# Kernel optimization log

Measured on AMD Instinct MI355X. Metric: run time of the kernel, lower is better.

## Reference

```python
"""Two-layer hybrid streaming-encoder trunk with parallel head groups per layer.

Each layer: pre-RMSNorm -> ONE combined input projection whose columns are split
into a chunked-band relative-bias attention group (8 heads x 64, QK-norm) and a
chunked gMLP spatial-gating group (8 channel groups x 64) -> per-group output
RMSNorm -> concatenation -> ONE output projection -> residual; then pre-RMSNorm
SwiGLU FFN -> residual. All mixing is chunk-causal with CHUNK = 64 frames.

Inputs:  x (BATCH, SEQ, D_MODEL) float32 plus per-layer parameters stacked on a
         leading DEPTH axis.
Output:  (BATCH, SEQ, D_MODEL)
"""
import jax, jax.numpy as jnp
from jax import lax

D_MODEL = 1024
BATCH = 8
SEQ = 2048
DEPTH = 2

CHUNK = 64
MIX_WIDTH = D_MODEL
ATT_HEADS = 8
HEAD_DIM = 64
ATT_WIDTH = ATT_HEADS * HEAD_DIM
LEFT_CHUNKS = 8
BAND = (LEFT_CHUNKS + 1) * CHUNK
MAX_REL = 2 * CHUNK
GMLP_WIDTH = MIX_WIDTH - ATT_WIDTH
GMLP_GROUPS = 8
GMLP_GROUP_DIM = GMLP_WIDTH // GMLP_GROUPS
GMLP_BLOCK = 128
D_FF = ((8 * D_MODEL // 3 + 255) // 256) * 256
IN_WIDTH = 3 * ATT_WIDTH + 2 * GMLP_WIDTH
EPS = 1e-6
NEG_INF = -1e30


def rmsnorm(x, g):
    x32 = x.astype(jnp.float32)
    y = x32 * lax.rsqrt(jnp.mean(x32 * x32, axis=-1, keepdims=True) + EPS)
    return (y * g.astype(jnp.float32)).astype(x.dtype)


def band_attention(q, k, v, q_g, k_g, rel_table):
    """Chunked attention: each chunk of CHUNK queries attends to its own chunk and
    the LEFT_CHUNKS previous chunks. q,k,v: (B, S, ATT_WIDTH). rel_table: (H, 2*MAX_REL+1)."""
    B, S, _ = q.shape
    nc = S // CHUNK
    shp = (B, nc, CHUNK, ATT_HEADS, HEAD_DIM)
    q = rmsnorm(q.reshape(shp), q_g)
    k = rmsnorm(k.reshape(shp), k_g)
    v = v.reshape(shp)
    pad = ((0, 0), (LEFT_CHUNKS, 0), (0, 0), (0, 0), (0, 0))
    kp = jnp.pad(k, pad)
    vp = jnp.pad(v, pad)
    k_band = jnp.concatenate([kp[:, j:j + nc] for j in range(LEFT_CHUNKS + 1)], axis=2)
    v_band = jnp.concatenate([vp[:, j:j + nc] for j in range(LEFT_CHUNKS + 1)], axis=2)
    scores = jnp.einsum('bnqhd,bnkhd->bhnqk', q, k_band).astype(jnp.float32) * (HEAD_DIM ** -0.5)
    q_pos = LEFT_CHUNKS * CHUNK + jnp.arange(CHUNK)[:, None]
    k_pos = jnp.arange(BAND)[None, :]
    rel_idx = jnp.clip(q_pos - k_pos, -MAX_REL, MAX_REL) + MAX_REL
    bias = rel_table[:, rel_idx].astype(jnp.float32)
    scores = scores + bias[None, :, None, :, :]
    key_chunk = jnp.arange(nc)[:, None] - LEFT_CHUNKS + (jnp.arange(BAND) // CHUNK)[None, :]
    valid = key_chunk >= 0
    scores = jnp.where(valid[None, None, :, None, :], scores, NEG_INF)
    p = jax.nn.softmax(scores, axis=-1).astype(v.dtype)
    out = jnp.einsum('bhnqk,bnkhd->bnqhd', p, v_band)
    return out.reshape(B, S, ATT_WIDTH)


def spatial_gating(u, vg, norm_g, w_s, b_s):
    """gMLP spatial gating unit over blocks of GMLP_BLOCK positions, per channel group.
    u, vg: (B, S, GMLP_WIDTH); w_s: (G, T, T); b_s: (G, T)."""
    B, S, _ = u.shape
    nb = S // GMLP_BLOCK
    u = jax.nn.gelu(u)
    vg = rmsnorm(jax.nn.gelu(vg), norm_g)
    vg = vg.reshape(B, nb, GMLP_BLOCK, GMLP_GROUPS, GMLP_GROUP_DIM)
    t = jnp.arange(GMLP_BLOCK)
    mask = (t[:, None] // CHUNK) >= (t[None, :] // CHUNK)
    w = jnp.where(mask[None], w_s, jnp.zeros_like(w_s))
    mixed = jnp.einsum('gts,bnsgc->bntgc', w, vg) + b_s.T[None, None, :, :, None]
    return u * mixed.reshape(B, S, GMLP_WIDTH)


def setup_inputs(seed: int = 0) -> dict:
    key = jax.random.key(seed)
    ks = jax.random.split(key, 16)
    f32 = jnp.float32
    nrm = lambda k, shp, s: jax.random.normal(k, shp, f32) * s
    return {
        "x": nrm(ks[0], (BATCH, SEQ, D_MODEL), 1.0),
        "mix_norm_g": 1.0 + nrm(ks[1], (DEPTH, D_MODEL), 0.02),
        "w_in": nrm(ks[2], (DEPTH, D_MODEL, IN_WIDTH), D_MODEL ** -0.5),
        "q_norm_g": 1.0 + nrm(ks[3], (DEPTH, HEAD_DIM), 0.02),
        "k_norm_g": 1.0 + nrm(ks[4], (DEPTH, HEAD_DIM), 0.02),
        "rel_bias": nrm(ks[5], (DEPTH, ATT_HEADS, 2 * MAX_REL + 1), 0.1),
        "sgu_norm_g": 1.0 + nrm(ks[6], (DEPTH, GMLP_WIDTH), 0.02),
        "w_spatial": nrm(ks[7], (DEPTH, GMLP_GROUPS, GMLP_BLOCK, GMLP_BLOCK), 0.5 * GMLP_BLOCK ** -0.5),
        "b_spatial": 1.0 + nrm(ks[8], (DEPTH, GMLP_GROUPS, GMLP_BLOCK), 0.01),
        "att_out_norm_g": 1.0 + nrm(ks[9], (DEPTH, ATT_WIDTH), 0.02),
        "gmlp_out_norm_g": 1.0 + nrm(ks[10], (DEPTH, GMLP_WIDTH), 0.02),
        "w_out": nrm(ks[11], (DEPTH, MIX_WIDTH, D_MODEL), MIX_WIDTH ** -0.5),
        "ffn_norm_g": 1.0 + nrm(ks[12], (DEPTH, D_MODEL), 0.02),
        "w_ffn_in": nrm(ks[13], (DEPTH, D_MODEL, 2 * D_FF), D_MODEL ** -0.5),
        "w_ffn_out": nrm(ks[14], (DEPTH, D_FF, D_MODEL), D_FF ** -0.5),
    }


def reference(x, mix_norm_g, w_in, q_norm_g, k_norm_g, rel_bias, sgu_norm_g, w_spatial,
              b_spatial, att_out_norm_g, gmlp_out_norm_g, w_out, ffn_norm_g, w_ffn_in,
              w_ffn_out):
    split_pts = [ATT_WIDTH, 2 * ATT_WIDTH, 3 * ATT_WIDTH, 3 * ATT_WIDTH + GMLP_WIDTH]
    for l in range(DEPTH):
        h = rmsnorm(x, mix_norm_g[l])
        proj = jnp.einsum('bsd,de->bse', h, w_in[l])
        q, k, v, u, vg = jnp.split(proj, split_pts, axis=-1)
        a = band_attention(q, k, v, q_norm_g[l], k_norm_g[l], rel_bias[l])
        g = spatial_gating(u, vg, sgu_norm_g[l], w_spatial[l], b_spatial[l])
        mix = jnp.concatenate([rmsnorm(a, att_out_norm_g[l]),
                               rmsnorm(g, gmlp_out_norm_g[l])], axis=-1)
        x = x + jnp.einsum('bse,ed->bsd', mix, w_out[l])
        h = rmsnorm(x, ffn_norm_g[l])
        gate, up = jnp.split(jnp.einsum('bsd,df->bsf', h, w_ffn_in[l]), 2, axis=-1)
        x = x + jnp.einsum('bsf,fd->bsd', jax.nn.silu(gate) * up, w_ffn_out[l])
    return x
```

## Files before the change

kernel.hip:

```cpp
#include <hip/hip_runtime.h>
#include <hip/hip_cooperative_groups.h>
#include <cstdio>
#include <cstdint>
namespace cg = cooperative_groups;
namespace pg8 {
#define PG8_LAS __attribute__((address_space(3)))
typedef unsigned short bf16_t;
typedef short bf16x8 __attribute__((ext_vector_type(8)));
typedef float f32x4 __attribute__((ext_vector_type(4)));
typedef unsigned u32x4 __attribute__((ext_vector_type(4)));
constexpr int BM = 256, BK = 64, HALF = 128, HTB = HALF * BK * 2  , STAGE_BYTES = 8 * HTB, NXCD = 8, WGM = 8;

__host__ __device__ __forceinline__ int lds_byte(int r, int c) { const int st = (r >> 4) * 2 + (c >> 5), rr = r & 15, cc = c & 31, ob = rr * 64 + cc * 2; return st * 1024 + (ob ^ (((ob >> 9) & 1) << 5)); }
__host__ __device__ __forceinline__ void stage_rc(int b, int& R, int& C) { const int st = b / 1024, sb = b % 1024, swz = sb ^ (((sb >> 9) & 1) << 5); R = (st >> 1) * 16 + swz / 64; C = (st & 1) * 32 + (swz % 64) / 2; }
__host__ __device__ __forceinline__ int perm32(int rho) { const int n = rho >> 4, i = rho & 15; return 8 * (i >> 2) + 4 * n + (i & 3); }

struct Unit { int pm, pn; };
struct Gemm { const bf16_t* A; const bf16_t* Bt; int M, N, K; };

struct StaticOrder {
    int nM, nN, nwg, G, c;
    __host__ __device__ void init(int M, int N, int G_, int c_) { nM = M / BM; nN = N / BM; nwg = nM * nN; G = G_; c = c_; }
    __host__ __device__ bool next(int i, Unit& u) const {
        const long L = (long)i * G + c; if (L >= nwg) return false;
// ... 339 lines not shown
    return b;
}
__device__ __forceinline__ void xcd_barrier_complete(unsigned* bar, unsigned x, unsigned& nloc, unsigned& nx) {
    const unsigned G = gridDim.x * gridDim.y * gridDim.z;
    unsigned sum, cnt, mine, sp = 0u;
    for (;;) {
        sum = 0u; cnt = 0u; mine = 0u;
#pragma unroll
        for (unsigned j = 0; j < 16; ++j) { const unsigned c = xb_ld(&bar[XB_XCNT(j)]); sum += c; cnt += (c > 0u) ? 1u : 0u; mine = (j == x) ? c : mine; }
        if (sum == G) break;
        __builtin_amdgcn_s_sleep(1);
        if ((++sp & 255u) == 0u) { if (xb_ld(&bar[XB_TMO])) break; if (sp > XB_SPIN_CAP) { atomicAdd(&bar[XB_TMO], 1u); break; } }
    }
    nloc = mine > 0u ? mine : 1u; nx = cnt > 0u ? cnt : 1u;
}

__device__ __forceinline__ void xcd_barrier(const XcdBarrier& b) {
    asm volatile("s_waitcnt vmcnt(0)" ::: "memory");
    __syncthreads();
    if (threadIdx.x == 0) {
        unsigned* bar = b.bar;
        __builtin_amdgcn_s_waitcnt(0);
        unsigned nloc = b.st[0], nx = b.st[1];
        if (nloc == 0u) { xcd_barrier_complete(bar, b.x, nloc, nx); b.st[0] = nloc; b.st[1] = nx; }
        const unsigned old = xb_add(&bar[XB_XSUB(b.x)], 1u);
        const unsigned gen = old / nloc;
        if (old + 1u == (gen + 1u) * nloc) {
            __builtin_amdgcn_fence(__ATOMIC_RELEASE, "agent");
            asm volatile("s_waitcnt vmcnt(0)" ::: "memory");
            const unsigned og = xb_add(&bar[XB_TOP], 1u);
            const unsigned tg = og / nx;
            if (og + 1u == (tg + 1u) * nx) xb_add(&bar[XB_TOPGEN], 1u);
            else XB_SPIN(xb_ld(&bar[XB_TOPGEN]) == tg, bar);
            __builtin_amdgcn_fence(__ATOMIC_ACQUIRE, "agent");
            xb_add(&bar[XB_XGEN(b.x)], 1u);
            asm volatile("s_waitcnt vmcnt(0)" ::: "memory");
        } else {
            XB_SPIN(xb_ld(&bar[XB_XGEN(b.x)]) == gen, bar);
            __builtin_amdgcn_fence(__ATOMIC_ACQUIRE, "agent");
            asm volatile("s_waitcnt vmcnt(0)" ::: "memory");
        }
    }
    __syncthreads();
}

#define GRID_BAR() do { XcdBarrier bar_; bar_.bar = (unsigned*)(kargs_ws() + WS_BAR); bar_.x = xb_xcc_id(); bar_.st = (volatile LAS unsigned*)(lds + MISC_OFF); xcd_barrier(bar_); } while (0)
struct Args { const float* in[15]; float* out; unsigned char* ws; };
typedef const __attribute__((address_space(4))) Args CArgs;
__device__ __forceinline__ CArgs* kargs();
__device__ __forceinline__ unsigned char* kargs_ws();
__device__ __forceinline__ CArgs* kargs() { CArgs* p = (CArgs*)__builtin_amdgcn_kernarg_segment_ptr(); asm volatile("" : "+s"(p)); return p; }
__device__ __forceinline__ unsigned char* kargs_ws() { return kargs()->ws; }

__device__ __forceinline__ void prologue(CArgs* a, LAS unsigned char* lds, int wave, int lane) {
    LAS unsigned char* scr = lds + wave * 16384;
    const int gw = blockIdx.x * NWAVES + wave, NGW = gridDim.x * NWAVES;
    constexpr int I_IN = (DM / 64) * (NIN / 64), I_OUT = (DM / 64) * (DM / 64), I_FIN = (DM / 64) * (NFF2 / 64), I_FOUT = (DFF / 64) * (DM / 64);
    constexpr int I_LAYER = I_IN + I_OUT + I_FIN + I_FOUT;
    for (int it = gw; it < DEPTH * I_LAYER; it += NGW) {
        const int l = it / I_LAYER; int r = it % I_LAYER;
        unsigned char* wb = a->ws + WS_W0 + (size_t)l * WS_WSTRIDE;
        if (r < I_IN) { const int nblk = NIN / 64, kb = r / nblk, nb = r % nblk;
            p0_transpose_item(a->in[2] + (size_t)l * DM * NIN, DM, NIN, (bf16*)(wb + WOFF_IN), 64 * kb, 64 * nb, map_in(64 * nb), map_in(64 * nb + 32), a->in[1] + l * DM, scr, lane); continue; } r -= I_IN;
        if (r < I_OUT) { const int nblk = DM / 64, kb = r / nblk, nb = r % nblk;
            p0_transpose_item(a->in[11] + (size_t)l * DM * DM, DM, DM, (bf16*)(wb + WOFF_OUT), 64 * kb, 64 * nb, 64 * nb, 64 * nb + 32, nullptr, scr, lane); continue; } r -= I_OUT;
        if (r < I_FIN) { const int nblk = NFF2 / 64, kb = r / nblk, nb = r % nblk;
            p0_transpose_item(a->in[13] + (size_t)l * DM * NFF2, DM, NFF2, (bf16*)(wb + WOFF_FIN), 64 * kb, 64 * nb, map_fin(64 * nb), map_fin(64 * nb + 32), a->in[12] + l * DM, scr, lane); continue; } r -= I_FIN;
        { const int nblk = DM / 64, kb = r / nblk, nb = r % nblk;
            p0_transpose_item(a->in[14] + (size_t)l * DFF * DM, DFF, DM, (bf16*)(wb + WOFF_FOUT), 64 * kb, 64 * nb, 64 * nb, 64 * nb + 32, nullptr, scr, lane); }
    }
    float* rowss = (float*)(a->ws + WS_ROWSS); bf16* xb = (bf16*)(a->ws + WS_XB);
    for (int m = gw; m < M; m += NGW) {
        const f32x4* xr = (const f32x4*)(a->in[0] + (size_t)m * DM) + lane;
        unsigned long long* o8 = (unsigned long long*)(xb + (size_t)m * DM) + lane;
        float s = 0.f;
#pragma unroll
        for (int j = 0; j < 4; ++j) { const f32x4 v = xr[64 * j]; s += (v.x * v.x + v.y * v.y) + (v.z * v.z + v.w * v.w);
            o8[64 * j] = (unsigned long long)pk2(v.x, v.y) | ((unsigned long long)pk2(v.z, v.w) << 32); }
        s = wave_sum(s);
        if (lane < 16) rowss[(size_t)m * 16 + lane] = lane == 0 ? s : 0.f;
    }
    { const float* wsp = a->in[7]; bf16* o = (bf16*)(a->ws + WS_WSP); const int gt = blockIdx.x * 512 + threadIdx.x, NT = gridDim.x * 512;
      for (int i = gt; i < DEPTH * 8 * 128 * 128; i += NT) { const int s = i & 127, t = (i >> 7) & 127; o[i] = (bf16)(((t >> 6) >= (s >> 6)) ? f2bf(wsp[i]) : 0u); } }
}

__device__ __forceinline__ void mixer_naive(CArgs* a, int l, LAS unsigned char* lds, int wave, int lane) {
    const bf16* P = (const bf16*)(a->ws + WS_PROJ); bf16* MIX = (bf16*)(a->ws + WS_MIX);
    const float* vgss = (const float*)(a->ws + WS_VGSS); const bf16* wsp = (const bf16*)(a->ws + WS_WSP) + (size_t)l * 8 * 128 * 128;
    const float* rel = a->in[5] + (size_t)l * 8 * 257; const float* sgu_g = a->in[6] + l * 512; const float* bsp = a->in[8] + l * 8 * 128;
    const float* ag = a->in[9] + l * 512; const float* gg = a->in[10] + l * 512;
    LAS float* red = (LAS float*)lds;
    for (int tok = blockIdx.x; tok < M; tok += gridDim.x) {
        const int b = tok / SEQ, t = tok % SEQ, c = t >> 6;
        const int h = wave;
        const float q = bf2f(P[(size_t)tok * NIN + h * 64 + lane]);
        float mx = -INFINITY, lsum = 0.f, o = 0.f;
        const int k0 = (c >= 8 ? c - 8 : 0) * 64, k1 = c * 64 + 63;
        for (int kt = k0; kt <= k1; ++kt) {
            const size_t kr = (size_t)(b * SEQ + kt) * NIN;
            float s = wave_sum(q * bf2f(P[kr + 512 + h * 64 + lane]));
            int d = t - kt; d = d < -128 ? -128 : (d > 128 ? 128 : d);
            s += rel[h * 257 + d + 128] * pg8::LOG2E;
            const float mn = fmaxf(mx, s), al = __builtin_amdgcn_exp2f(mx - mn), p = __builtin_amdgcn_exp2f(s - mn);
            lsum = lsum * al + p; o = o * al + p * bf2f(P[kr + 1024 + h * 64 + lane]); mx = mn;
        }
        o = o / lsum;
        const int g = wave, nb = t >> 7, tp = t & 127, ns = tp < 64 ? 64 : 128;
        float mixd = 0.f;
        for (int s = 0; s < ns; ++s) {
            const int srow = b * SEQ + nb * 128 + s;
            const f32x4* pv = (const f32x4*)(vgss + (size_t)srow * 8); const f32x4 p0 = pv[0], p1 = pv[1];
            const float rs = __builtin_amdgcn_rsqf((((p0[0] + p0[1]) + (p0[2] + p0[3])) + ((p1[0] + p1[1]) + (p1[2] + p1[3]))) * (1.0f / 512.0f) + pg8::RMS_EPS);
            mixd += bf2f(wsp[(g * 128 + tp) * 128 + s]) * (bf2f(P[(size_t)srow * NIN + 2048 + g * 64 + lane]) * rs * sgu_g[g * 64 + lane]);
        }
        const float gv = bf2f(P[(size_t)tok * NIN + 1536 + g * 64 + lane]) * (mixd + bsp[g * 128 + tp]);
        const float so = wave_sum(o * o), sg = wave_sum(gv * gv);
        __syncthreads();
        if (lane == 0) { red[wave] = so; red[8 + wave] = sg; }
        __syncthreads();
        float ta = 0.f, tg = 0.f;
#pragma unroll
        for (int w = 0; w < 8; ++w) { ta += red[w]; tg += red[8 + w]; }
        const float ra = __builtin_amdgcn_rsqf(ta * (1.0f / 512.0f) + pg8::RMS_EPS), rg = __builtin_amdgcn_rsqf(tg * (1.0f / 512.0f) + pg8::RMS_EPS);
        MIX[(size_t)tok * DM + h * 64 + lane] = (bf16)f2bf(o * ra * ag[h * 64 + lane]);
        MIX[(size_t)tok * DM + 512 + g * 64 + lane] = (bf16)f2bf(gv * rg * gg[g * 64 + lane]);
    }
    __syncthreads();
}

#ifndef FAST_MIXER
#define FAST_MIXER 1
#endif
#ifndef PHM
#define PHM 31
#endif
#ifndef REPM
#define REPM 0
#endif
#define REPEAT(bit) for (int rep_ = 0; rep_ < (((REPM) >> (bit)) & 1) + 1; ++rep_)
namespace mx {
typedef float f32x16 __attribute__((ext_vector_type(16)));
typedef short bf16x8 __attribute__((ext_vector_type(8)));
typedef short s16x4 __attribute__((ext_vector_type(4)));
typedef unsigned u32x2 __attribute__((ext_vector_type(2)));
constexpr int TBL_OFF = 131072;
constexpr int RED_OFF = TBL_OFF + 8 * 260 * 4;
__device__ __forceinline__ int crow(int r, int hi) { return (r & 3) + 8 * (r >> 2) + 4 * hi; }
__device__ __forceinline__ int vimg(int row, int chunk) { return row * 128 + ((chunk * 16) ^ (((row >> 1) & 1) << 6)); }
__device__ __forceinline__ s16x4 tr64(LAS unsigned char* p) { return __builtin_bit_cast(s16x4, __builtin_amdgcn_ds_read_tr16_b64_v4i16((LAS s16x4*)p)); }
__device__ __forceinline__ bf16x8 cat8(s16x4 a, s16x4 b) { return (bf16x8){a[0], a[1], a[2], a[3], b[0], b[1], b[2], b[3]}; }
__device__ __forceinline__ unsigned cvtpk(float lo, float hi) { unsigned r; asm("v_cvt_pk_bf16_f32 %0, %1, %2" : "=v"(r) : "v"(lo), "v"(hi)); return r; }
#define MX_FENCE() asm volatile("" ::: "memory")

__device__ __forceinline__ void attn_task(const bf16* P, int b, int c, int half, int h, LAS unsigned char* wl, const LAS float* tbl, int lane, f32x16 (&o)[2]) {
    const int r32 = lane & 31, hi = lane >> 5;
    const size_t tok0 = (size_t)b * SEQ + c * 64 + half * 32;
    bf16x8 qf[4];
#pragma unroll
    for (int d0 = 0; d0 < 4; ++d0) qf[d0] = *(const bf16x8*)(P + (tok0 + r32) * NIN + h * 64 + d0 * 16 + hi * 8);
#pragma unroll
    for (int r = 0; r < 16; ++r) { o[0][r] = 0.f; o[1][r] = 0.f; }
    float m = -INFINITY, l = 0.f;
    const int kc0 = c >= 8 ? c - 8 : 0;
    const int dhalf = (lane >> 4) & 1, qq = (lane & 15) >> 2, p4 = lane & 3;
    int vb[2];
#pragma unroll
    for (int dt = 0; dt < 2; ++dt) vb[dt] = (4 * hi + qq) * 128 + ((64 * dt + 32 * dhalf + 8 * p4) ^ ((qq >> 1) << 6));
    const int prow = lane >> 3, pch = lane & 7;
    bf16x8 kf[2][4];
    const unsigned koff = (unsigned)(r32 * NIN + hi * 8) * 2u, voff = (unsigned)(prow * NIN + (pch ^ (((lane >> 4) & 1) << 2)) * 8) * 2u;
#define MX_LOADK(kc) do { const char* kp_ = (const char*)(P + ((size_t)b * SEQ + (kc) * 64) * NIN + 512 + h * 64); \
        _Pragma("unroll") for (int kt = 0; kt < 2; ++kt) _Pragma("unroll") for (int d0 = 0; d0 < 4; ++d0) kf[kt][d0] = *(const bf16x8*)(kp_ + (size_t)(kt * 32 * NIN + d0 * 16) * 2 + koff); } while (0)
#define MX_LOADV(kc, bufo) do { const char* vp_ = (const char*)(P + ((size_t)b * SEQ + (kc) * 64) * NIN + 1024 + h * 64); \
        _Pragma("unroll") for (int i = 0; i < 8; ++i) __builtin_amdgcn_global_load_lds((const unsigned*)(vp_ + (size_t)(i * 8 * NIN) * 2 + voff), (LAS unsigned*)(wl + (bufo) + i * 1024), 16, 0, 0); } while (0)
    MX_LOADK(kc0); MX_LOADV(kc0, 0);
    int buf = 0;
    for (int kc = kc0; kc <= c; ++kc) {
        const int j = kc - c + 8;
        LAS unsigned char* vt = wl + buf * 8192;
        asm volatile("s_waitcnt vmcnt(0)" ::: "memory");
        if (kc < c) MX_LOADV(kc + 1, (buf ^ 1) * 8192);
        f32x16 st[2];
        if (j <= 5) { const float bc = tbl[256];
#pragma unroll
            for (int r = 0; r < 16; ++r) { st[0][r] = bc; st[1][r] = bc; } }
        else { int D0 = 64 * (8 - j) + half * 32 + r32 - 4 * hi; asm volatile("" : "+v"(D0));
#pragma unroll
            for (int kt = 0; kt < 2; ++kt)
#pragma unroll
                for (int r = 0; r < 16; ++r) { int idx = D0 - (32 * kt + (r & 3) + 8 * (r >> 2)); idx = idx < -128 ? -128 : (idx > 128 ? 128 : idx); st[kt][r] = tbl[idx + 128]; } }
#pragma unroll
        for (int kt = 0; kt < 2; ++kt)
#pragma unroll
            for (int d0 = 0; d0 < 4; ++d0) st[kt] = __builtin_amdgcn_mfma_f32_32x32x16_bf16(kf[kt][d0], qf[d0], st[kt], 0, 0, 0);
        if (kc < c) { MX_LOADK(kc + 1); }
        float mxv = fmaxf(st[0][0], st[1][0]);
#pragma unroll
        for (int r = 1; r < 16; ++r) mxv = fmaxf(mxv, fmaxf(st[0][r], st[1][r]));
        mxv = fmaxf(mxv, __shfl_xor(mxv, 32));
        const float mn = fmaxf(m, mxv), al = __builtin_amdgcn_exp2f(m - mn); m = mn;
        float rs = 0.f;
#pragma unroll
        for (int kt = 0; kt < 2; ++kt)
#pragma unroll
            for (int r = 0; r < 16; ++r) { const float p = __builtin_amdgcn_exp2f(st[kt][r] - mn); st[kt][r] = p; rs += p; }
        l = l * al + rs;
#pragma unroll
        for (int r = 0; r < 16; ++r) { o[0][r] *= al; o[1][r] *= al; }
        bf16x8 pf[4];
#pragma unroll
        for (int s = 0; s < 4; ++s) { v4u w; const int kt = s >> 1, r0 = 8 * (s & 1);
            w.x = cvtpk(st[kt][r0 + 0], st[kt][r0 + 1]); w.y = cvtpk(st[kt][r0 + 2], st[kt][r0 + 3]); w.z = cvtpk(st[kt][r0 + 4], st[kt][r0 + 5]); w.w = cvtpk(st[kt][r0 + 6], st[kt][r0 + 7]);
            pf[s] = __builtin_bit_cast(bf16x8, w); }
#pragma unroll
        for (int dt = 0; dt < 2; ++dt)
#pragma unroll
            for (int s = 0; s < 4; ++s) { const s16x4 a0 = tr64(vt + vb[dt] + (16 * s) * 128), a1 = tr64(vt + vb[dt] + (16 * s + 8) * 128);
                o[dt] = __builtin_amdgcn_mfma_f32_32x32x16_bf16(cat8(a0, a1), pf[s], o[dt], 0, 0, 0); }
        MX_FENCE();
        buf ^= 1;
    }
#undef MX_LOADK
#undef MX_LOADV
    l += __shfl_xor(l, 32);
    const float inv = 1.0f / l;
#pragma unroll
    for (int r = 0; r < 16; ++r) { o[0][r] *= inv; o[1][r] *= inv; }
}

__device__ __forceinline__ void sgu_task(const bf16* P, const float* vgss, const bf16* wsp_l, const float* sgu_g, const float* bsp_l, int b, int c, int half, int g, LAS unsigned char* wl, int lane, f32x16 (&o)[2]) {
    const int r32 = lane & 31, hi = lane >> 5;
    const int nb = c >> 1, cb = c & 1, tpos0 = cb * 64 + half * 32, ns = cb ? 128 : 64;
    const size_t srow0 = (size_t)b * SEQ + nb * 128, tok0 = (size_t)b * SEQ + c * 64 + half * 32;
    const int prow = lane >> 3, pch = lane & 7;
    const f32x4 g0 = *(const f32x4*)(sgu_g + g * 64 + pch * 8), g1 = *(const f32x4*)(sgu_g + g * 64 + pch * 8 + 4);
    MX_FENCE();
#pragma unroll 4
    for (int i = 0; i < ns / 8; ++i) {
        const int row = prow + 8 * i; const size_t srow = srow0 + row;
        const f32x4 p0 = *(const f32x4*)(vgss + srow * 8), p1 = *(const f32x4*)(vgss + srow * 8 + 4);
        const float rs = __builtin_amdgcn_rsqf((((p0[0] + p0[1]) + (p0[2] + p0[3])) + ((p1[0] + p1[1]) + (p1[2] + p1[3]))) * (1.0f / 512.0f) + pg8::RMS_EPS);
        const v4u raw = *(const v4u*)(P + srow * NIN + 2048 + g * 64 + pch * 8);
        v4u w;
        w.x = cvtpk(__builtin_bit_cast(float, raw.x << 16) * rs * g0[0], __builtin_bit_cast(float, raw.x & 0xffff0000u) * rs * g0[1]);
        w.y = cvtpk(__builtin_bit_cast(float, raw.y << 16) * rs * g0[2], __builtin_bit_cast(float, raw.y & 0xffff0000u) * rs * g0[3]);
        w.z = cvtpk(__builtin_bit_cast(float, raw.z << 16) * rs * g1[0], __builtin_bit_cast(float, raw.z & 0xffff0000u) * rs * g1[1]);
        w.w = cvtpk(__builtin_bit_cast(float, raw.w << 16) * rs * g1[2], __builtin_bit_cast(float, raw.w & 0xffff0000u) * rs * g1[3]);
        *(LAS v4u*)(wl + vimg(row, pch)) = w;
    }
    MX_FENCE();
#pragma unroll
    for (int r = 0; r < 16; ++r) { o[0][r] = 0.f; o[1][r] = 0.f; }
    const int dhalf = (lane >> 4) & 1, qq = (lane & 15) >> 2, p4 = lane & 3;
    int vbs[2];
#pragma unroll
    for (int ct = 0; ct < 2; ++ct) vbs[ct] = (8 * hi + qq) * 128 + ((64 * ct + 32 * dhalf + 8 * p4) ^ ((qq >> 1) << 6));
    const bf16* wrow = wsp_l + ((size_t)g * 128 + tpos0 + r32) * 128 + hi * 8;
#pragma unroll 4
    for (int step = 0; step < ns / 16; ++step) {
        const bf16x8 wf = *(const bf16x8*)(wrow + 16 * step);
#pragma unroll
        for (int ct = 0; ct < 2; ++ct) { const s16x4 a0 = tr64(wl + vbs[ct] + (16 * step) * 128), a1 = tr64(wl + vbs[ct] + (16 * step + 4) * 128);
            o[ct] = __builtin_amdgcn_mfma_f32_32x32x16_bf16(cat8(a0, a1), wf, o[ct], 0, 0, 0); }
    }
    MX_FENCE();
    const float bt = bsp_l[g * 128 + tpos0 + r32];
    const bf16* up = P + (tok0 + r32) * NIN + 1536 + g * 64 + 4 * hi;
#pragma unroll
    for (int ct = 0; ct < 2; ++ct)
#pragma unroll
        for (int rg = 0; rg < 4; ++rg) { const u32x2 uu = *(const u32x2*)(up + 32 * ct + 8 * rg);
            o[ct][4 * rg + 0] = __builtin_bit_cast(float, uu.x << 16) * (o[ct][4 * rg + 0] + bt); o[ct][4 * rg + 1] = __builtin_bit_cast(float, uu.x & 0xffff0000u) * (o[ct][4 * rg + 1] + bt);
            o[ct][4 * rg + 2] = __builtin_bit_cast(float, uu.y << 16) * (o[ct][4 * rg + 2] + bt); o[ct][4 * rg + 3] = __builtin_bit_cast(float, uu.y & 0xffff0000u) * (o[ct][4 * rg + 3] + bt); }
}

__device__ __forceinline__ void norm_store(const f32x16 (&o)[2], LAS float* red, int wave, int lane, const float* gain, bf16* dst) {
    const int r32 = lane & 31, hi = lane >> 5;
    float ss = 0.f;
#pragma unroll
    for (int r = 0; r < 16; ++r) ss += o[0][r] * o[0][r] + o[1][r] * o[1][r];
    ss += __shfl_xor(ss, 32);
    if (hi == 0) red[wave * 32 + r32] = ss;
    __syncthreads();
    float tot = 0.f;
#pragma unroll
    for (int w = 0; w < 8; ++w) tot += red[w * 32 + r32];
    const float rn = __builtin_amdgcn_rsqf(tot * (1.0f / 512.0f) + pg8::RMS_EPS);
#pragma unroll
    for (int ct = 0; ct < 2; ++ct)
#pragma unroll
        for (int rg = 0; rg < 4; ++rg) { const int ch = 32 * ct + 8 * rg + 4 * hi; const f32x4 gv = *(const f32x4*)(gain + ch);
            u32x2 w; w.x = cvtpk(o[ct][4 * rg + 0] * rn * gv[0], o[ct][4 * rg + 1] * rn * gv[1]); w.y = cvtpk(o[ct][4 * rg + 2] * rn * gv[2], o[ct][4 * rg + 3] * rn * gv[3]);
            *(u32x2*)(dst + (size_t)r32 * DM + ch) = w; }
}

__device__ __forceinline__ void mixer_fast(CArgs* a, int l, LAS unsigned char* lds, int wave, int lane) {
    const bf16* P = (const bf16*)(a->ws + WS_PROJ); bf16* MIX = (bf16*)(a->ws + WS_MIX);
    const float* vgss = (const float*)(a->ws + WS_VGSS); const bf16* wsp_l = (const bf16*)(a->ws + WS_WSP) + (size_t)l * 8 * 128 * 128;
    const float* rel = a->in[5] + (size_t)l * 8 * 257; const float* sgu_g = a->in[6] + l * 512; const float* bsp_l = a->in[8] + l * 8 * 128;
    const float* ag = a->in[9] + l * 512; const float* gg = a->in[10] + l * 512;
    LAS float* tbl = (LAS float*)(lds + TBL_OFF); LAS float* red = (LAS float*)(lds + RED_OFF);
    for (int i = threadIdx.x; i < 8 * 257; i += NWAVES * 64) { const int h = i / 257, k = i % 257; tbl[h * 260 + k] = rel[i] * pg8::LOG2E; }
    __syncthreads();
    LAS unsigned char* wl = lds + wave * 16384;
    for (int u = blockIdx.x; u < NB * (SEQ / 64); u += gridDim.x) {
        const int b = u & 7, c = u >> 3;
#pragma nounroll
        for (int half = 0; half < 2; ++half) {
            const size_t tok0 = (size_t)b * SEQ + c * 64 + half * 32;
            f32x16 o[2];
            attn_task(P, b, c, half, wave, wl, tbl + wave * 260, lane, o);
            norm_store(o, red, wave, lane, ag + wave * 64, MIX + tok0 * DM + wave * 64);
            sgu_task(P, vgss, wsp_l, sgu_g, bsp_l, b, c, half, wave, wl, lane, o);
            norm_store(o, red + 256, wave, lane, gg + wave * 64, MIX + tok0 * DM + 512 + wave * 64);
        }
    }
    __syncthreads();
}
}

__global__ void __launch_bounds__(NWAVES * 64, 2) fwd_megakernel(Args a_unused) {
    extern __shared__ __attribute__((aligned(16))) unsigned char lds_raw[];
    LAS unsigned char* lds = (LAS unsigned char*)lds_raw;
    if (threadIdx.x < 16) ((LAS unsigned*)(lds + MISC_OFF))[threadIdx.x] = 0u;
    __syncthreads();
    (void)xcd_barrier_post((unsigned*)(kargs_ws() + WS_BAR), (volatile LAS unsigned*)(lds + MISC_OFF));
    { const int tid = threadIdx.x, lane = tid & 63, wave = __builtin_amdgcn_readfirstlane(tid >> 6);
      REPEAT(0) prologue(kargs(), lds, wave, lane); }
    GRID_BAR();
#if (REPM >> 6) & 1
    for (int i_ = 0; i_ < 10; ++i_) GRID_BAR();
#endif
#pragma nounroll
    for (int l = 0; l < DEPTH; ++l) {
#if PHM & 1
        REPEAT(1) {
            CArgs* a = kargs(); unsigned char* ws = a->ws; unsigned char* wb = ws + WS_W0 + (size_t)l * WS_WSTRIDE;
            pg8::Gemm g{(const bf16*)(ws + WS_XB), (const bf16*)(wb + WOFF_IN), M, NIN, DM}; pg8::StaticOrder S; S.init(M, NIN, (int)gridDim.x, (int)blockIdx.x);
            pg8::EpiInProj E{(bf16*)(ws + WS_PROJ), (const float*)(ws + WS_ROWSS), (float*)(ws + WS_VGSS), a->in[3] + l * 64, a->in[4] + l * 64};
            pg8::gemm_phase<pg8::EpiInProj, pg8::StaticOrder, true, true>(lds, g, S, E);
        }
#endif
        GRID_BAR();
#if PHM & 2
        REPEAT(2) { int tid = threadIdx.x; asm volatile("" : "+v"(tid)); const int lane = tid & 63, wave = __builtin_amdgcn_readfirstlane(tid >> 6);
#if FAST_MIXER
          mx::mixer_fast(kargs(), l, lds, wave, lane);
#else
          mixer_naive(kargs(), l, lds, wave, lane);
#endif
        }
#endif
        GRID_BAR();
#if PHM & 4
        REPEAT(3) {
            CArgs* a = kargs(); unsigned char* ws = a->ws; unsigned char* wb = ws + WS_W0 + (size_t)l * WS_WSTRIDE; float* xo = a->out;
            float* xw = (((REPM >> 3) & 1) && rep_ == 0) ? (float*)(ws + 84 * MiB) : xo;
            pg8::Gemm g{(const bf16*)(ws + WS_MIX), (const bf16*)(wb + WOFF_OUT), M, DM, DM}; pg8::StaticOrder S; S.init(M, DM, (int)gridDim.x, (int)blockIdx.x);
            pg8::EpiResid E{l == 0 ? a->in[0] : (const float*)xo, xw, (bf16*)(ws + WS_XB), (float*)(ws + WS_ROWSS)};
            pg8::gemm_phase<pg8::EpiResid, pg8::StaticOrder, true, true>(lds, g, S, E);
        }
#endif
        GRID_BAR();
#if PHM & 8
        REPEAT(4) {
            CArgs* a = kargs(); unsigned char* ws = a->ws; unsigned char* wb = ws + WS_W0 + (size_t)l * WS_WSTRIDE;
            pg8::Gemm g{(const bf16*)(ws + WS_XB), (const bf16*)(wb + WOFF_FIN), M, NFF2, DM}; pg8::StaticOrder S; S.init(M, NFF2, (int)gridDim.x, (int)blockIdx.x);
            pg8::EpiSwiGLU E{(bf16*)(ws + WS_HID), (const float*)(ws + WS_ROWSS)};
            pg8::gemm_phase<pg8::EpiSwiGLU, pg8::StaticOrder, true, true>(lds, g, S, E);
        }
#endif
        GRID_BAR();
#if PHM & 16
        REPEAT(5) {
            CArgs* a = kargs(); unsigned char* ws = a->ws; unsigned char* wb = ws + WS_W0 + (size_t)l * WS_WSTRIDE; float* xo = a->out;
            float* xw = (((REPM >> 5) & 1) && rep_ == 0) ? (float*)(ws + 192 * MiB) : xo;
            pg8::Gemm g{(const bf16*)(ws + WS_HID), (const bf16*)(wb + WOFF_FOUT), M, DM, DFF}; pg8::StaticOrder S; S.init(M, DM, (int)gridDim.x, (int)blockIdx.x);
            pg8::EpiResid E{xo, xw, (bf16*)(ws + WS_XB), (float*)(ws + WS_ROWSS)};
            pg8::gemm_phase<pg8::EpiResid, pg8::StaticOrder, true, true>(lds, g, S, E);
        }
#endif
        if (l + 1 < DEPTH) GRID_BAR();
    }
}

extern "C" void kernel_launch(void* const* d_in, const int* in_sizes, int n_in, void* d_out, int out_size, void* d_ws, size_t ws_size, hipStream_t stream) {
    static int grid = 0;
    if (grid == 0) {
        if (n_in != 15 || in_sizes[0] != M * DM || out_size != M * DM || ws_size < WS_END) { fprintf(stderr, "kernel_launch: unexpected shapes (n_in %d, ws %zu)\n", n_in, ws_size); grid = -1; return; }
        int dev = 0, cus = 0, per_cu = 0;
        hipGetDevice(&dev); hipDeviceGetAttribute(&cus, hipDeviceAttributeMultiprocessorCount, dev);
        if (hipFuncSetAttribute((const void*)fwd_megakernel, hipFuncAttributeMaxDynamicSharedMemorySize, LDS_BYTES) != hipSuccess) { fprintf(stderr, "kernel_launch: hipFuncSetAttribute failed\n"); grid = -1; return; }
        if (hipOccupancyMaxActiveBlocksPerMultiprocessor(&per_cu, (const void*)fwd_megakernel, NWAVES * 64, LDS_BYTES) != hipSuccess || per_cu < 1) { fprintf(stderr, "kernel_launch: occupancy query failed (%d)\n", per_cu); (void)hipGetLastError(); per_cu = 1; }
        grid = cus * (per_cu > 1 ? 1 : per_cu);
    }
    if (grid < 0) return;
    if (hipMemsetAsync((char*)d_ws + WS_BAR, 0, BAR_ZERO_BYTES, stream) != hipSuccess) { fprintf(stderr, "kernel_launch: hipMemsetAsync failed\n"); return; }
    Args a{};
    for (int i = 0; i < 15; ++i) a.in[i] = (const float*)d_in[i];
    a.out = (float*)d_out; a.ws = (unsigned char*)d_ws;
    void* args[] = {&a};
    hipError_t e = hipLaunchCooperativeKernel((const void*)fwd_megakernel, dim3(grid), dim3(NWAVES * 64), args, LDS_BYTES, stream);
    if (e != hipSuccess) fprintf(stderr, "cooperative launch failed: %s (grid %d)\n", hipGetErrorString(e), grid);
}
```

Before: 1.140 ms.

## Process full 64-query chunk per wave, staging K through LDS via DMA

Each wave now handles both 32-query halves of a chunk in one pass, so every K/V band tile and spatial-weight fragment is loaded once and reused for two query tiles instead of being reloaded per half. K is now brought into LDS with global_load_lds using a swizzled layout and read back from LDS, and V uses a single buffer region with explicit vmcnt/lgkmcnt waits to overlap transfers. The SGU task likewise computes two token tiles per LDS read of the gated input. Accumulator register usage doubles, which risks lower occupancy or spills, and the reduction scratch layout grows.

Measured after the change: 1.086 ms. -4.8%, faster.

```diff
diff --git a/kernel.hip b/kernel.hip
--- a/kernel.hip
+++ b/kernel.hip
@@ -515,86 +515,103 @@
 __device__ __forceinline__ unsigned cvtpk(float lo, float hi) { unsigned r; asm("v_cvt_pk_bf16_f32 %0, %1, %2" : "=v"(r) : "v"(lo), "v"(hi)); return r; }
 #define MX_FENCE() asm volatile("" ::: "memory")
 
-__device__ __forceinline__ void attn_task(const bf16* P, int b, int c, int half, int h, LAS unsigned char* wl, const LAS float* tbl, int lane, f32x16 (&o)[2]) {
+__device__ __forceinline__ void attn_task(const bf16* P, int b, int c, int h, LAS unsigned char* wl, const LAS float* tbl, int lane, f32x16 (&o)[2][2]) {
     const int r32 = lane & 31, hi = lane >> 5;
-    const size_t tok0 = (size_t)b * SEQ + c * 64 + half * 32;
-    bf16x8 qf[4];
-#pragma unroll
-    for (int d0 = 0; d0 < 4; ++d0) qf[d0] = *(const bf16x8*)(P + (tok0 + r32) * NIN + h * 64 + d0 * 16 + hi * 8);
-#pragma unroll
-    for (int r = 0; r < 16; ++r) { o[0][r] = 0.f; o[1][r] = 0.f; }
-    float m = -INFINITY, l = 0.f;
+    const size_t tok0 = (size_t)b * SEQ + c * 64;
+    bf16x8 qf[2][4];
+#pragma unroll
+    for (int qt = 0; qt < 2; ++qt)
+#pragma unroll
+        for (int d0 = 0; d0 < 4; ++d0) qf[qt][d0] = *(const bf16x8*)(P + (tok0 + 32 * qt + r32) * NIN + h * 64 + d0 * 16 + hi * 8);
+#pragma unroll
+    for (int r = 0; r < 16; ++r) { o[0][0][r] = 0.f; o[0][1][r] = 0.f; o[1][0][r] = 0.f; o[1][1][r] = 0.f; }
+    float m[2] = {-INFINITY, -INFINITY}, l[2] = {0.f, 0.f};
     const int kc0 = c >= 8 ? c - 8 : 0;
     const int dhalf = (lane >> 4) & 1, qq = (lane & 15) >> 2, p4 = lane & 3;
     int vb[2];
 #pragma unroll
-    for (int dt = 0; dt < 2; ++dt) vb[dt] = (4 * hi + qq) * 128 + ((64 * dt + 32 * dhalf + 8 * p4) ^ ((qq >> 1) << 6));
+    for (int dt = 0; dt < 2; ++dt) vb[dt] = 8192 + (4 * hi + qq) * 128 + ((64 * dt + 32 * dhalf + 8 * p4) ^ ((qq >> 1) << 6));
     const int prow = lane >> 3, pch = lane & 7;
-    bf16x8 kf[2][4];
-    const unsigned koff = (unsigned)(r32 * NIN + hi * 8) * 2u, voff = (unsigned)(prow * NIN + (pch ^ (((lane >> 4) & 1) << 2)) * 8) * 2u;
-#define MX_LOADK(kc) do { const char* kp_ = (const char*)(P + ((size_t)b * SEQ + (kc) * 64) * NIN + 512 + h * 64); \
-        _Pragma("unroll") for (int kt = 0; kt < 2; ++kt) _Pragma("unroll") for (int d0 = 0; d0 < 4; ++d0) kf[kt][d0] = *(const bf16x8*)(kp_ + (size_t)(kt * 32 * NIN + d0 * 16) * 2 + koff); } while (0)
-#define MX_LOADV(kc, bufo) do { const char* vp_ = (const char*)(P + ((size_t)b * SEQ + (kc) * 64) * NIN + 1024 + h * 64); \
-        _Pragma("unroll") for (int i = 0; i < 8; ++i) __builtin_amdgcn_global_load_lds((const unsigned*)(vp_ + (size_t)(i * 8 * NIN) * 2 + voff), (LAS unsigned*)(wl + (bufo) + i * 1024), 16, 0, 0); } while (0)
-    MX_LOADK(kc0); MX_LOADV(kc0, 0);
-    int buf = 0;
+    const unsigned voff = (unsigned)(prow * NIN + (pch ^ (((lane >> 4) & 1) << 2)) * 8) * 2u;
+    const unsigned koff0 = (unsigned)(prow * NIN + (pch ^ (lane >> 4)) * 8) * 2u, koff1 = (unsigned)(prow * NIN + (pch ^ (lane >> 4) ^ 4) * 8) * 2u;
+    const int swz = (r32 >> 1) & 7;
+    int ka[4];
+#pragma unroll
+    for (int d0 = 0; d0 < 4; ++d0) ka[d0] = r32 * 128 + (((2 * d0 + hi) ^ swz) * 16);
+#define MX_DMAK(kc) do { const char* kp_ = (const char*)(P + ((size_t)b * SEQ + (kc) * 64) * NIN + 512 + h * 64); \
+        _Pragma("unroll") for (int i = 0; i < 8; ++i) __builtin_amdgcn_global_load_lds((const unsigned*)(kp_ + (size_t)(i * 8 * NIN) * 2 + ((i & 1) ? koff1 : koff0)), (LAS unsigned*)(wl + i * 1024), 16, 0, 0); } while (0)
+#define MX_DMAV(kc) do { const char* vp_ = (const char*)(P + ((size_t)b * SEQ + (kc) * 64) * NIN + 1024 + h * 64); \
+        _Pragma("unroll") for (int i = 0; i < 8; ++i) __builtin_amdgcn_global_load_lds((const unsigned*)(vp_ + (size_t)(i * 8 * NIN) * 2 + voff), (LAS unsigned*)(wl + 8192 + i * 1024), 16, 0, 0); } while (0)
+    MX_DMAK(kc0);
     for (int kc = kc0; kc <= c; ++kc) {
         const int j = kc - c + 8;
-        LAS unsigned char* vt = wl + buf * 8192;
-        asm volatile("s_waitcnt vmcnt(0)" ::: "memory");
-        if (kc < c) MX_LOADV(kc + 1, (buf ^ 1) * 8192);
-        f32x16 st[2];
-        if (j <= 5) { const float bc = tbl[256];
-#pragma unroll
-            for (int r = 0; r < 16; ++r) { st[0][r] = bc; st[1][r] = bc; } }
-        else { int D0 = 64 * (8 - j) + half * 32 + r32 - 4 * hi; asm volatile("" : "+v"(D0));
+        MX_DMAV(kc);
+        asm volatile("s_waitcnt vmcnt(8)" ::: "memory");
+        bf16x8 kf[2][4];
+#pragma unroll
+        for (int kt = 0; kt < 2; ++kt)
+#pragma unroll
+            for (int d0 = 0; d0 < 4; ++d0) kf[kt][d0] = *(const LAS bf16x8*)(wl + kt * 4096 + ka[d0]);
+        asm volatile("s_waitcnt lgkmcnt(0)" ::: "memory");
+        if (kc < c) MX_DMAK(kc + 1);
+#pragma unroll
+        for (int qt = 0; qt < 2; ++qt) {
+            f32x16 st[2];
+            if (j <= 5) { const float bc = tbl[256];
+#pragma unroll
+                for (int r = 0; r < 16; ++r) { st[0][r] = bc; st[1][r] = bc; } }
+            else { int D0 = 64 * (8 - j) + 32 * qt + r32 - 4 * hi; asm volatile("" : "+v"(D0));
+#pragma unroll
+                for (int kt = 0; kt < 2; ++kt)
+#pragma unroll
+                    for (int r = 0; r < 16; ++r) { int idx = D0 - (32 * kt + (r & 3) + 8 * (r >> 2)); idx = idx < -128 ? -128 : (idx > 128 ? 128 : idx); st[kt][r] = tbl[idx + 128]; } }
 #pragma unroll
             for (int kt = 0; kt < 2; ++kt)
 #pragma unroll
-                for (int r = 0; r < 16; ++r) { int idx = D0 - (32 * kt + (r & 3) + 8 * (r >> 2)); idx = idx < -128 ? -128 : (idx > 128 ? 128 : idx); st[kt][r] = tbl[idx + 128]; } }
-#pragma unroll
-        for (int kt = 0; kt < 2; ++kt)
-#pragma unroll
-            for (int d0 = 0; d0 < 4; ++d0) st[kt] = __builtin_amdgcn_mfma_f32_32x32x16_bf16(kf[kt][d0], qf[d0], st[kt], 0, 0, 0);
-        if (kc < c) { MX_LOADK(kc + 1); }
-        float mxv = fmaxf(st[0][0], st[1][0]);
-#pragma unroll
-        for (int r = 1; r < 16; ++r) mxv = fmaxf(mxv, fmaxf(st[0][r], st[1][r]));
-        mxv = fmaxf(mxv, __shfl_xor(mxv, 32));
-        const float mn = fmaxf(m, mxv), al = __builtin_amdgcn_exp2f(m - mn); m = mn;
-        float rs = 0.f;
-#pragma unroll
-        for (int kt = 0; kt < 2; ++kt)
-#pragma unroll
-            for (int r = 0; r < 16; ++r) { const float p = __builtin_amdgcn_exp2f(st[kt][r] - mn); st[kt][r] = p; rs += p; }
-        l = l * al + rs;
-#pragma unroll
-        for (int r = 0; r < 16; ++r) { o[0][r] *= al; o[1][r] *= al; }
-        bf16x8 pf[4];
-#pragma unroll
-        for (int s = 0; s < 4; ++s) { v4u w; const int kt = s >> 1, r0 = 8 * (s & 1);
-            w.x = cvtpk(st[kt][r0 + 0], st[kt][r0 + 1]); w.y = cvtpk(st[kt][r0 + 2], st[kt][r0 + 3]); w.z = cvtpk(st[kt][r0 + 4], st[kt][r0 + 5]); w.w = cvtpk(st[kt][r0 + 6], st[kt][r0 + 7]);
-            pf[s] = __builtin_bit_cast(bf16x8, w); }
-#pragma unroll
-        for (int dt = 0; dt < 2; ++dt)
-#pragma unroll
-            for (int s = 0; s < 4; ++s) { const s16x4 a0 = tr64(vt + vb[dt] + (16 * s) * 128), a1 = tr64(vt + vb[dt] + (16 * s + 8) * 128);
-                o[dt] = __builtin_amdgcn_mfma_f32_32x32x16_bf16(cat8(a0, a1), pf[s], o[dt], 0, 0, 0); }
+                for (int d0 = 0; d0 < 4; ++d0) st[kt] = __builtin_amdgcn_mfma_f32_32x32x16_bf16(kf[kt][d0], qf[qt][d0], st[kt], 0, 0, 0);
+            float mxv = fmaxf(st[0][0], st[1][0]);
+#pragma unroll
+            for (int r = 1; r < 16; ++r) mxv = fmaxf(mxv, fmaxf(st[0][r], st[1][r]));
+            mxv = fmaxf(mxv, __shfl_xor(mxv, 32));
+            const float mn = fmaxf(m[qt], mxv), al = __builtin_amdgcn_exp2f(m[qt] - mn); m[qt] = mn;
+            float rs = 0.f;
+#pragma unroll
+            for (int kt = 0; kt < 2; ++kt)
+#pragma unroll
+                for (int r = 0; r < 16; ++r) { const float p = __builtin_amdgcn_exp2f(st[kt][r] - mn); st[kt][r] = p; rs += p; }
+            l[qt] = l[qt] * al + rs;
+#pragma unroll
+            for (int r = 0; r < 16; ++r) { o[qt][0][r] *= al; o[qt][1][r] *= al; }
+            bf16x8 pf[4];
+#pragma unroll
+            for (int s = 0; s < 4; ++s) { v4u w; const int kt = s >> 1, r0 = 8 * (s & 1);
+                w.x = cvtpk(st[kt][r0 + 0], st[kt][r0 + 1]); w.y = cvtpk(st[kt][r0 + 2], st[kt][r0 + 3]); w.z = cvtpk(st[kt][r0 + 4], st[kt][r0 + 5]); w.w = cvtpk(st[kt][r0 + 6], st[kt][r0 + 7]);
+                pf[s] = __builtin_bit_cast(bf16x8, w); }
+            if (qt == 0) { if (kc < c) asm volatile("s_waitcnt vmcnt(8)" ::: "memory"); else asm volatile("s_waitcnt vmcnt(0)" ::: "memory"); }
+#pragma unroll
+            for (int dt = 0; dt < 2; ++dt) { s16x4 va[4], vc[4]; const unsigned vaddr = (unsigned)(uintptr_t)(wl + vb[dt]);
+#pragma unroll
+                for (int s = 0; s < 4; ++s) { asm volatile("ds_read_b64_tr_b16 %0, %1 offset:%c2" : "=&v"(va[s]) : "v"(vaddr), "i"(16 * s * 128) : "memory");
+                                              asm volatile("ds_read_b64_tr_b16 %0, %1 offset:%c2" : "=&v"(vc[s]) : "v"(vaddr), "i"((16 * s + 8) * 128) : "memory"); }
+                asm volatile("s_waitcnt lgkmcnt(0)" : "+v"(va[0]), "+v"(va[1]), "+v"(va[2]), "+v"(va[3]), "+v"(vc[0]), "+v"(vc[1]), "+v"(vc[2]), "+v"(vc[3]) :: "memory");
+#pragma unroll
+                for (int s = 0; s < 4; ++s) o[qt][dt] = __builtin_amdgcn_mfma_f32_32x32x16_bf16(cat8(va[s], vc[s]), pf[s], o[qt][dt], 0, 0, 0); }
+        }
         MX_FENCE();
-        buf ^= 1;
-    }
-#undef MX_LOADK
-#undef MX_LOADV
-    l += __shfl_xor(l, 32);
-    const float inv = 1.0f / l;
-#pragma unroll
-    for (int r = 0; r < 16; ++r) { o[0][r] *= inv; o[1][r] *= inv; }
-}
-
-__device__ __forceinline__ void sgu_task(const bf16* P, const float* vgss, const bf16* wsp_l, const float* sgu_g, const float* bsp_l, int b, int c, int half, int g, LAS unsigned char* wl, int lane, f32x16 (&o)[2]) {
+    }
+#undef MX_DMAK
+#undef MX_DMAV
+#pragma unroll
+    for (int qt = 0; qt < 2; ++qt) { float lt = l[qt]; lt += __shfl_xor(lt, 32); const float inv = 1.0f / lt;
+#pragma unroll
+        for (int r = 0; r < 16; ++r) { o[qt][0][r] *= inv; o[qt][1][r] *= inv; } }
+}
+
+__device__ __forceinline__ void sgu_task(const bf16* P, const float* vgss, const bf16* wsp_l, const float* sgu_g, const float* bsp_l, int b, int c, int g, LAS unsigned char* wl, int lane_in, f32x16 (&o)[2][2]) {
+    int lane = lane_in; asm volatile("" : "+v"(lane));
     const int r32 = lane & 31, hi = lane >> 5;
-    const int nb = c >> 1, cb = c & 1, tpos0 = cb * 64 + half * 32, ns = cb ? 128 : 64;
-    const size_t srow0 = (size_t)b * SEQ + nb * 128, tok0 = (size_t)b * SEQ + c * 64 + half * 32;
+    const int nb = c >> 1, cb = c & 1, ns = cb ? 128 : 64;
+    const size_t srow0 = (size_t)b * SEQ + nb * 128, tok0 = (size_t)b * SEQ + c * 64;
     const int prow = lane >> 3, pch = lane & 7;
     const f32x4 g0 = *(const f32x4*)(sgu_g + g * 64 + pch * 8), g1 = *(const f32x4*)(sgu_g + g * 64 + pch * 8 + 4);
     MX_FENCE();
@@ -613,48 +630,56 @@
     }
     MX_FENCE();
 #pragma unroll
-    for (int r = 0; r < 16; ++r) { o[0][r] = 0.f; o[1][r] = 0.f; }
+    for (int r = 0; r < 16; ++r) { o[0][0][r] = 0.f; o[0][1][r] = 0.f; o[1][0][r] = 0.f; o[1][1][r] = 0.f; }
     const int dhalf = (lane >> 4) & 1, qq = (lane & 15) >> 2, p4 = lane & 3;
     int vbs[2];
 #pragma unroll
     for (int ct = 0; ct < 2; ++ct) vbs[ct] = (8 * hi + qq) * 128 + ((64 * ct + 32 * dhalf + 8 * p4) ^ ((qq >> 1) << 6));
-    const bf16* wrow = wsp_l + ((size_t)g * 128 + tpos0 + r32) * 128 + hi * 8;
-#pragma unroll 4
+    const bf16* wrow = wsp_l + ((size_t)g * 128 + cb * 64 + r32) * 128 + hi * 8;
+#pragma unroll 2
     for (int step = 0; step < ns / 16; ++step) {
-        const bf16x8 wf = *(const bf16x8*)(wrow + 16 * step);
+        const bf16x8 wf0 = *(const bf16x8*)(wrow + 16 * step), wf1 = *(const bf16x8*)(wrow + 32 * 128 + 16 * step);
 #pragma unroll
         for (int ct = 0; ct < 2; ++ct) { const s16x4 a0 = tr64(wl + vbs[ct] + (16 * step) * 128), a1 = tr64(wl + vbs[ct] + (16 * step + 4) * 128);
-            o[ct] = __builtin_amdgcn_mfma_f32_32x32x16_bf16(cat8(a0, a1), wf, o[ct], 0, 0, 0); }
+            const bf16x8 af = cat8(a0, a1);
+            o[0][ct] = __builtin_amdgcn_mfma_f32_32x32x16_bf16(af, wf0, o[0][ct], 0, 0, 0);
+            o[1][ct] = __builtin_amdgcn_mfma_f32_32x32x16_bf16(af, wf1, o[1][ct], 0, 0, 0); }
     }
     MX_FENCE();
-    const float bt = bsp_l[g * 128 + tpos0 + r32];
-    const bf16* up = P + (tok0 + r32) * NIN + 1536 + g * 64 + 4 * hi;
-#pragma unroll
-    for (int ct = 0; ct < 2; ++ct)
-#pragma unroll
-        for (int rg = 0; rg < 4; ++rg) { const u32x2 uu = *(const u32x2*)(up + 32 * ct + 8 * rg);
-            o[ct][4 * rg + 0] = __builtin_bit_cast(float, uu.x << 16) * (o[ct][4 * rg + 0] + bt); o[ct][4 * rg + 1] = __builtin_bit_cast(float, uu.x & 0xffff0000u) * (o[ct][4 * rg + 1] + bt);
-            o[ct][4 * rg + 2] = __builtin_bit_cast(float, uu.y << 16) * (o[ct][4 * rg + 2] + bt); o[ct][4 * rg + 3] = __builtin_bit_cast(float, uu.y & 0xffff0000u) * (o[ct][4 * rg + 3] + bt); }
-}
-
-__device__ __forceinline__ void norm_store(const f32x16 (&o)[2], LAS float* red, int wave, int lane, const float* gain, bf16* dst) {
+#pragma unroll
+    for (int tt = 0; tt < 2; ++tt) {
+        const float bt = bsp_l[g * 128 + cb * 64 + 32 * tt + r32];
+        const bf16* up = P + (tok0 + 32 * tt + r32) * NIN + 1536 + g * 64 + 4 * hi;
+#pragma unroll
+        for (int ct = 0; ct < 2; ++ct)
+#pragma unroll
+            for (int rg = 0; rg < 4; ++rg) { const u32x2 uu = *(const u32x2*)(up + 32 * ct + 8 * rg);
+                o[tt][ct][4 * rg + 0] = __builtin_bit_cast(float, uu.x << 16) * (o[tt][ct][4 * rg + 0] + bt); o[tt][ct][4 * rg + 1] = __builtin_bit_cast(float, uu.x & 0xffff0000u) * (o[tt][ct][4 * rg + 1] + bt);
+                o[tt][ct][4 * rg + 2] = __builtin_bit_cast(float, uu.y << 16) * (o[tt][ct][4 * rg + 2] + bt); o[tt][ct][4 * rg + 3] = __builtin_bit_cast(float, uu.y & 0xffff0000u) * (o[tt][ct][4 * rg + 3] + bt); }
+    }
+}
+
+__device__ __forceinline__ void norm_store(const f32x16 (&o)[2][2], LAS float* red, int wave, int lane_in, const float* gain, bf16* dst) {
+    int lane = lane_in; asm volatile("" : "+v"(lane));
     const int r32 = lane & 31, hi = lane >> 5;
-    float ss = 0.f;
-#pragma unroll
-    for (int r = 0; r < 16; ++r) ss += o[0][r] * o[0][r] + o[1][r] * o[1][r];
-    ss += __shfl_xor(ss, 32);
-    if (hi == 0) red[wave * 32 + r32] = ss;
+#pragma unroll
+    for (int tt = 0; tt < 2; ++tt) { float ss = 0.f;
+#pragma unroll
+        for (int r = 0; r < 16; ++r) ss += o[tt][0][r] * o[tt][0][r] + o[tt][1][r] * o[tt][1][r];
+        ss += __shfl_xor(ss, 32);
+        if (hi == 0) red[wave * 64 + tt * 32 + r32] = ss; }
     __syncthreads();
-    float tot = 0.f;
-#pragma unroll
-    for (int w = 0; w < 8; ++w) tot += red[w * 32 + r32];
-    const float rn = __builtin_amdgcn_rsqf(tot * (1.0f / 512.0f) + pg8::RMS_EPS);
-#pragma unroll
-    for (int ct = 0; ct < 2; ++ct)
-#pragma unroll
-        for (int rg = 0; rg < 4; ++rg) { const int ch = 32 * ct + 8 * rg + 4 * hi; const f32x4 gv = *(const f32x4*)(gain + ch);
-            u32x2 w; w.x = cvtpk(o[ct][4 * rg + 0] * rn * gv[0], o[ct][4 * rg + 1] * rn * gv[1]); w.y = cvtpk(o[ct][4 * rg + 2] * rn * gv[2], o[ct][4 * rg + 3] * rn * gv[3]);
-            *(u32x2*)(dst + (size_t)r32 * DM + ch) = w; }
+#pragma unroll
+    for (int tt = 0; tt < 2; ++tt) { float tot = 0.f;
+#pragma unroll
+        for (int w = 0; w < 8; ++w) tot += red[w * 64 + tt * 32 + r32];
+        const float rn = __builtin_amdgcn_rsqf(tot * (1.0f / 512.0f) + pg8::RMS_EPS);
+#pragma unroll
+        for (int ct = 0; ct < 2; ++ct)
+#pragma unroll
+            for (int rg = 0; rg < 4; ++rg) { const int ch = 32 * ct + 8 * rg + 4 * hi; const f32x4 gv = *(const f32x4*)(gain + ch);
+                u32x2 w; w.x = cvtpk(o[tt][ct][4 * rg + 0] * rn * gv[0], o[tt][ct][4 * rg + 1] * rn * gv[1]); w.y = cvtpk(o[tt][ct][4 * rg + 2] * rn * gv[2], o[tt][ct][4 * rg + 3] * rn * gv[3]);
+                *(u32x2*)(dst + (size_t)(32 * tt + r32) * DM + ch) = w; } }
 }
 
 __device__ __forceinline__ void mixer_fast(CArgs* a, int l, LAS unsigned char* lds, int wave, int lane) {
@@ -668,15 +693,12 @@
     LAS unsigned char* wl = lds + wave * 16384;
     for (int u = blockIdx.x; u < NB * (SEQ / 64); u += gridDim.x) {
         const int b = u & 7, c = u >> 3;
-#pragma nounroll
-        for (int half = 0; half < 2; ++half) {
-            const size_t tok0 = (size_t)b * SEQ + c * 64 + half * 32;
-            f32x16 o[2];
-            attn_task(P, b, c, half, wave, wl, tbl + wave * 260, lane, o);
-            norm_store(o, red, wave, lane, ag + wave * 64, MIX + tok0 * DM + wave * 64);
-            sgu_task(P, vgss, wsp_l, sgu_g, bsp_l, b, c, half, wave, wl, lane, o);
-            norm_store(o, red + 256, wave, lane, gg + wave * 64, MIX + tok0 * DM + 512 + wave * 64);
-        }
+        const size_t tok0 = (size_t)b * SEQ + c * 64;
+        f32x16 o[2][2];
+        attn_task(P, b, c, wave, wl, tbl + wave * 260, lane, o);
+        norm_store(o, red, wave, lane, ag + wave * 64, MIX + tok0 * DM + wave * 64);
+        sgu_task(P, vgss, wsp_l, sgu_g, bsp_l, b, c, wave, wl, lane, o);
+        norm_store(o, red + 512, wave, lane, gg + wave * 64, MIX + tok0 * DM + 512 + wave * 64);
     }
     __syncthreads();
 }
```
